# Kernel optimization log

Measured on AMD Instinct MI355X. Metric: run time of the kernel, lower is better.

## Reference

```python
"""Hybrid parallel-head-group backbone block for a diffusion / flow-matching generator.

Four trunk layers. Each layer has a single mixer sub-layer with Hymba-style parallel
head groups: one combined input projection whose columns are partitioned among
  A) chunked spatial-gating MLP (gMLP SGU, bidirectional 128x128 position mixing per head group),
  B) windowed grouped-query attention (+-128 tokens, banded 128-query blocks, learned sink logit,
     2-D axial rotary on latent tokens),
  C) FNet Fourier mixing (real part of 2-D DFT over positions x group channels) + per-group linear map,
each branch multiplied by its own SiLU gate path (Mamba-block style widening), outputs concatenated
and sent through one output projection. Sandwich RMSNorm with adaLN shift/scale/gate from SiLU(c)
(latent) or SiLU(c_ctx) (context prefix). Context tokens share the layer weights, read only context;
latent tokens read context keys/values in the same softmax as their window.

Inputs:  x (BATCH, SEQ, D_MODEL), c (BATCH, D_MODEL), ctx (BATCH, CTX_LEN, D_MODEL), c_ctx (D_MODEL,),
         per-layer parameters stacked on a leading DEPTH axis.
Output:  latent stream (BATCH, SEQ, D_MODEL).
"""
import jax, jax.numpy as jnp
from jax import lax

D_MODEL = 2048
BATCH = 2
SEQ = 8192
DEPTH = 4

CTX_LEN = 256
GRID_W = 64
CHUNK = 128
EPS = 1e-6

A_HEADS = 4
A_DIM = 128
A_WIDTH = A_HEADS * A_DIM
B_HEADS = 8
B_KV_HEADS = 2
HEAD_DIM = 128
B_GROUP = B_HEADS // B_KV_HEADS
B_WIDTH = B_HEADS * HEAD_DIM
B_KV_WIDTH = B_KV_HEADS * HEAD_DIM
WINDOW = 128
ROPE_THETA = 10000.0
ROPE_FREQS = HEAD_DIM // 4
C_GROUPS = 4
C_DIM = 128
C_WIDTH = C_GROUPS * C_DIM

MIX_WIDTH = A_WIDTH + B_WIDTH + C_WIDTH
SPLIT_SIZES = (A_WIDTH, A_WIDTH, A_WIDTH, B_WIDTH, B_KV_WIDTH, B_KV_WIDTH, B_WIDTH, C_WIDTH, C_WIDTH)
IN_COLS = 3 * A_WIDTH + 2 * B_WIDTH + 2 * B_KV_WIDTH + 2 * C_WIDTH
NEG_INF = -1e30


def rmsnorm(x, g):
    xf = x.astype(jnp.float32)
    y = xf * lax.rsqrt(jnp.mean(xf * xf, axis=-1, keepdims=True) + EPS)
    return (y * g.astype(jnp.float32)).astype(x.dtype)


def split_cols(proj):
    idx, acc = [], 0
    for s in SPLIT_SIZES[:-1]:
        acc += s
        idx.append(acc)
    return jnp.split(proj, idx, axis=-1)


def rope_tables(row, col):
    freqs = ROPE_THETA ** (-jnp.arange(ROPE_FREQS, dtype=jnp.float32) / ROPE_FREQS)
    ang = jnp.stack([row.astype(jnp.float32)[:, None] * freqs,
                     col.astype(jnp.float32)[:, None] * freqs], axis=1)
    ang = jnp.broadcast_to(ang[:, :, None, :], (ang.shape[0], 2, 2, ROPE_FREQS))
    ang = ang.reshape(ang.shape[0], HEAD_DIM)
    return jnp.cos(ang), jnp.sin(ang)


def rope_2d(x, cos, sin):
    shp = x.shape
    xf = x.astype(jnp.float32).reshape(*shp[:-1], 2, 2, ROPE_FREQS)
    rot = jnp.stack([-xf[..., 1, :], xf[..., 0, :]], axis=-2).reshape(shp)
    out = xf.reshape(shp) * cos[None, :, None, :] + rot * sin[None, :, None, :]
    return out.astype(x.dtype)


def chunk_gmlp(u, v, g_sgu, w_s, b_s):
    bsz, t, _ = v.shape
    nc = t // CHUNK
    vn = rmsnorm(v, g_sgu).reshape(bsz, nc, CHUNK, A_HEADS, A_DIM)
    mixed = jnp.einsum('hpq,bcqhd->bcphd', w_s, vn) + b_s.T[None, None, :, :, None]
    return u * mixed.reshape(bsz, t, A_WIDTH)


def fourier_mix(xc, w_f, b_f):
    bsz, t, _ = xc.shape
    xg = xc.reshape(bsz, t, C_GROUPS, C_DIM).astype(jnp.float32)
    y = jnp.fft.fft2(xg, axes=(1, 3), norm='ortho').real.astype(xc.dtype)
    y = jnp.einsum('btgc,gcd->btgd', y, w_f) + b_f
    return y.reshape(bsz, t, C_WIDTH)


def sink_column(sink, shape_prefix):
    s = sink.astype(jnp.float32).reshape(B_KV_HEADS, B_GROUP)
    return jnp.broadcast_to(s[:, :, None, None], shape_prefix + (1,))


def window_attention(q, k, v, k_ctx, v_ctx, sink):
    bsz, s, _, dh = q.shape
    nb = s // CHUNK
    scale = dh ** -0.5
    pad = ((0, 0), (CHUNK, CHUNK), (0, 0), (0, 0))
    kp = jnp.pad(k, pad).reshape(bsz, nb + 2, CHUNK, B_KV_HEADS, dh)
    vp = jnp.pad(v, pad).reshape(bsz, nb + 2, CHUNK, B_KV_HEADS, dh)
    kw = jnp.concatenate([kp[:, :-2], kp[:, 1:-1], kp[:, 2:]], axis=2)
    vw = jnp.concatenate([vp[:, :-2], vp[:, 1:-1], vp[:, 2:]], axis=2)
    qb = q.reshape(bsz, nb, CHUNK, B_KV_HEADS, B_GROUP, dh)
    s_loc = jnp.einsum('bnqkgd,bnjkd->bnkgqj', qb, kw).astype(jnp.float32) * scale
    s_ctx = jnp.einsum('bnqkgd,bmkd->bnkgqm', qb, k_ctx).astype(jnp.float32) * scale
    a = jnp.arange(CHUNK)[:, None]
    j = jnp.arange(3 * CHUNK)[None, :]
    blk = jnp.arange(nb)[:, None, None]
    key_pos = blk * CHUNK - CHUNK + j
    mask = (jnp.abs(j - CHUNK - a) <= WINDOW)[None] & (key_pos >= 0) & (key_pos < s)
    s_loc = jnp.where(mask[None, :, None, None], s_loc, NEG_INF)
    sk = sink_column(sink, (bsz, nb, B_KV_HEADS, B_GROUP, CHUNK))
    n_ctx = k_ctx.shape[1]
    p = jax.nn.softmax(jnp.concatenate([sk, s_ctx, s_loc], axis=-1), axis=-1)
    p_ctx = p[..., 1:1 + n_ctx].astype(v.dtype)
    p_loc = p[..., 1 + n_ctx:].astype(v.dtype)
    o = (jnp.einsum('bnkgqm,bmkd->bnqkgd', p_ctx, v_ctx)
         + jnp.einsum('bnkgqj,bnjkd->bnqkgd', p_loc, vw))
    return o.reshape(bsz, s, B_WIDTH)


def context_attention(q, k, v, sink):
    bsz, n, _, dh = q.shape
    qg = q.reshape(bsz, n, B_KV_HEADS, B_GROUP, dh)
    s = jnp.einsum('blkgd,bmkd->bkglm', qg, k).astype(jnp.float32) * (dh ** -0.5)
    sk = sink_column(sink, (bsz, B_KV_HEADS, B_GROUP, n))
    p = jax.nn.softmax(jnp.concatenate([sk, s], axis=-1), axis=-1)[..., 1:].astype(v.dtype)
    o = jnp.einsum('bkglm,bmkd->blkgd', p, v)
    return o.reshape(bsz, n, B_WIDTH)


def mixer_branches(proj, attn_fn, g_sgu, w_s, b_s, w_f, b_f):
    a_u, a_v, a_g, b_q, b_k, b_v, b_g, c_x, c_g = split_cols(proj)
    y_a = chunk_gmlp(jax.nn.gelu(a_u), jax.nn.gelu(a_v), g_sgu, w_s, b_s) * jax.nn.silu(a_g)
    y_b = attn_fn(b_q, b_k, b_v) * jax.nn.silu(b_g)
    y_c = fourier_mix(c_x, w_f, b_f) * jax.nn.silu(c_g)
    return jnp.concatenate([y_a, y_b, y_c], axis=-1)


def heads(t, n_heads):
    return t.reshape(t.shape[0], t.shape[1], n_heads, HEAD_DIM)


def setup_inputs(seed: int = 0) -> dict:
    key = jax.random.key(seed)
    ks = jax.random.split(key, 20)
    nrm = jax.random.normal
    f32 = jnp.float32
    return {
        "x": nrm(ks[0], (BATCH, SEQ, D_MODEL), f32),
        "c": nrm(ks[1], (BATCH, D_MODEL), f32),
        "ctx": nrm(ks[2], (BATCH, CTX_LEN, D_MODEL), f32),
        "c_ctx": nrm(ks[3], (D_MODEL,), f32),
        "w_mod": nrm(ks[4], (DEPTH, D_MODEL, 3 * D_MODEL), f32) * D_MODEL ** -0.5,
        "b_mod": nrm(ks[5], (DEPTH, 3 * D_MODEL), f32) * 0.01,
        "g_pre": 1.0 + 0.01 * nrm(ks[6], (DEPTH, D_MODEL), f32),
        "g_post": 1.0 + 0.01 * nrm(ks[7], (DEPTH, D_MODEL), f32),
        "w_in": nrm(ks[8], (DEPTH, D_MODEL, IN_COLS), f32) * D_MODEL ** -0.5,
        "w_out": nrm(ks[9], (DEPTH, MIX_WIDTH, D_MODEL), f32) * MIX_WIDTH ** -0.5,
        "g_sgu": 1.0 + 0.01 * nrm(ks[10], (DEPTH, A_WIDTH), f32),
        "w_sgu": nrm(ks[11], (DEPTH, A_HEADS, CHUNK, CHUNK), f32) * CHUNK ** -0.5,
        "b_sgu": nrm(ks[12], (DEPTH, A_HEADS, CHUNK), f32) * 0.01,
        "sink": nrm(ks[13], (DEPTH, B_HEADS), f32) * 0.5,
        "w_fourier": nrm(ks[14], (DEPTH, C_GROUPS, C_DIM, C_DIM), f32) * C_DIM ** -0.5,
        "b_fourier": nrm(ks[15], (DEPTH, C_GROUPS, C_DIM), f32) * 0.01,
    }


def reference(x, c, ctx, c_ctx, w_mod, b_mod, g_pre, g_post, w_in, w_out,
              g_sgu, w_sgu, b_sgu, sink, w_fourier, b_fourier):
    s = x.shape[1]
    rows = s // GRID_W
    row = jnp.repeat(jnp.arange(rows), GRID_W)
    col = jnp.tile(jnp.arange(GRID_W), rows)
    cos, sin = rope_tables(row, col)
    silu_c = jax.nn.silu(c)
    silu_cc = jax.nn.silu(c_ctx)

    for l in range(DEPTH):
        last = l == DEPTH - 1
        shift, scale, gate = jnp.split(silu_c @ w_mod[l] + b_mod[l], 3, axis=-1)
        shift_c, scale_c, gate_c = jnp.split(silu_cc @ w_mod[l] + b_mod[l], 3, axis=-1)

        h = rmsnorm(x, g_pre[l]) * (1.0 + scale[:, None]) + shift[:, None]
        h_c = rmsnorm(ctx, g_pre[l]) * (1.0 + scale_c) + shift_c
        proj = h @ w_in[l]
        proj_c = h_c @ w_in[l]

        pc = split_cols(proj_c)
        k_ctx = heads(pc[4], B_KV_HEADS)
        v_ctx = heads(pc[5], B_KV_HEADS)
        sink_l = sink[l]

        def latent_attn(bq, bk, bv):
            q = rope_2d(heads(bq, B_HEADS), cos, sin)
            k = rope_2d(heads(bk, B_KV_HEADS), cos, sin)
            return window_attention(q, k, heads(bv, B_KV_HEADS), k_ctx, v_ctx, sink_l)

        y = mixer_branches(proj, latent_attn, g_sgu[l], w_sgu[l], b_sgu[l],
                           w_fourier[l], b_fourier[l])
        y = rmsnorm(y @ w_out[l], g_post[l])
        x_new = x + gate[:, None] * y

        if not last:
            def ctx_attn(bq, bk, bv):
                return context_attention(heads(bq, B_HEADS), heads(bk, B_KV_HEADS),
                                         heads(bv, B_KV_HEADS), sink_l)

            y_c = mixer_branches(proj_c, ctx_attn, g_sgu[l], w_sgu[l], b_sgu[l],
                                 w_fourier[l], b_fourier[l])
            y_c = rmsnorm(y_c @ w_out[l], g_post[l])
            ctx = ctx + gate_c * y_c
        x = x_new
    return x
```

## Files before the change

kernel.hip:

```cpp
#include <hip/hip_runtime.h>
#include <hip/hip_cooperative_groups.h>
#include <cstdio>
#include <cstdint>
namespace cg = cooperative_groups;

#define LAS __attribute__((address_space(3)))
typedef unsigned short bf16_t;
typedef short bf16x8 __attribute__((ext_vector_type(8)));
typedef short bf16x4 __attribute__((ext_vector_type(4)));
typedef float f32x4 __attribute__((ext_vector_type(4)));
typedef unsigned u32x2 __attribute__((ext_vector_type(2)));
typedef unsigned u32x4 __attribute__((ext_vector_type(4)));

constexpr int DM = 2048, SEQ = 8192, NB = 2, DEPTH = 4, CTXL = 256;
constexpr int MLAT = NB * SEQ;
constexpr int MROWS = MLAT + NB * CTXL;
constexpr int NCOL = 5632;
constexpr int C_AU = 0, C_AV = 512, C_AG = 1024, C_Q = 1536, C_K = 2560, C_V = 2816, C_BG = 3072, C_ZR = 4096, C_CG = 5120;
constexpr float EPS = 1e-6f;
constexpr float QSCALE = 0.08838834764831845f * 1.4426950408889634f;
constexpr float LOG2E = 1.4426950408889634f;

constexpr size_t AL(size_t x) { return (x + 255) & ~(size_t)255; }
constexpr size_t O_WINT = 0;
constexpr size_t O_WOUTT = O_WINT + AL((size_t)DEPTH * NCOL * DM * 2);
constexpr size_t O_WCX = O_WOUTT + AL((size_t)DEPTH * DM * DM * 2);
constexpr size_t O_MTF = O_WCX + AL((size_t)DEPTH * DM * 512 * 2);
constexpr size_t O_MODP = O_MTF + AL((size_t)DEPTH * 1024 * 512 * 2);
constexpr size_t O_MOD = O_MODP + AL((size_t)DEPTH * 32 * 3 * 6144 * 4);
constexpr size_t O_ROPE = O_MOD + AL((size_t)DEPTH * 3 * 6144 * 4);
constexpr size_t O_TWID = O_ROPE + AL((size_t)128 * 32 * 8);
constexpr size_t O_F128 = O_TWID + AL((size_t)8192 * 8);
constexpr size_t O_F64 = O_F128 + AL((size_t)256 * 256 * 2);
constexpr size_t O_DCTX = O_F64 + AL((size_t)64 * 128 * 2);
constexpr size_t O_XC = O_DCTX + AL((size_t)256 * 512 * 2);
constexpr size_t O_HMIX = O_XC + AL((size_t)512 * DM * 4);
constexpr size_t O_PROJ = O_HMIX + AL((size_t)MROWS * DM * 2);
constexpr size_t O_AVT = O_PROJ + AL((size_t)MROWS * NCOL * 2);
constexpr size_t O_VT = O_AVT + AL((size_t)132 * 512 * 128 * 2);
constexpr size_t O_VTC = O_VT + AL((size_t)NB * 2 * 128 * SEQ * 2);
constexpr size_t O_ZT = O_VTC + AL((size_t)NB * 2 * 128 * CTXL * 2);
constexpr size_t O_ZTC = O_ZT + AL((size_t)NB * 512 * 64 * 256 * 2);
constexpr size_t O_BINT = O_ZTC + AL((size_t)NB * 512 * 512 * 2);
constexpr size_t O_YC = O_BINT + AL((size_t)NB * 128 * 512 * 128 * 2);
constexpr size_t O_BAR = O_YC + AL((size_t)512 * DM * 2);
constexpr size_t WS_END = O_BAR + 16384;

struct Params {
    const float *x, *c, *ctx, *c_ctx, *w_mod, *b_mod, *g_pre, *g_post, *w_in, *w_out, *g_sgu, *w_sgu, *b_sgu, *sink, *w_f, *b_f;
    float* out;
    unsigned char* ws;
};

__device__ __forceinline__ Params load_params() {
#if defined(__HIP_DEVICE_COMPILE__)
    auto p = __builtin_amdgcn_kernarg_segment_ptr(); asm volatile("" : "+s"(p));
    return *(const __attribute__((address_space(4))) Params*)p;
#else
    return Params{};
#endif
}
__device__ __forceinline__ int lv(int x) { asm volatile("" : "+v"(x)); return x; }
template <class T> __device__ __forceinline__ T* ls(T* p) { asm volatile("" : "+s"(p)); return p; }
__device__ __forceinline__ unsigned cvt_pk_bf16(float lo, float hi) { unsigned r; asm volatile("v_cvt_pk_bf16_f32 %0, %1, %2" : "=v"(r) : "v"(lo), "v"(hi)); return r; }
__device__ __forceinline__ bf16_t f2bf(float v) { return (bf16_t)(cvt_pk_bf16(v, 0.f) & 0xffffu); }
__device__ __forceinline__ float bf2f(unsigned b) { return __uint_as_float(b << 16); }
__device__ __forceinline__ float bflo(unsigned w) { return __uint_as_float(w << 16); }
__device__ __forceinline__ float bfhi(unsigned w) { return __uint_as_float(w & 0xffff0000u); }
__device__ __forceinline__ float gelu_t(float x) { const float u2 = x * (x * x * (-2.f * 0.7978845608028654f * 0.044715f * 1.4426950408889634f) + (-2.f * 0.7978845608028654f * 1.4426950408889634f)); return x * __builtin_amdgcn_rcpf(1.f + __builtin_amdgcn_exp2f(u2)); }
__device__ __forceinline__ float silu_f(float x) { return x * __builtin_amdgcn_rcpf(1.f + __builtin_amdgcn_exp2f(x * -1.4426950408889634f)); }
__device__ __forceinline__ float wave_sum(float v) {
#pragma unroll
    for (int o = 1; o < 64; o <<= 1) v += __shfl_xor(v, o);
    return v;
}
__device__ __forceinline__ float xor16_max(float x) { auto r = __builtin_amdgcn_permlane16_swap(__float_as_uint(x), __float_as_uint(x), false, false); return fmaxf(__uint_as_float(r[0]), __uint_as_float(r[1])); }
__device__ __forceinline__ float xor32_max(float x) { auto r = __builtin_amdgcn_permlane32_swap(__float_as_uint(x), __float_as_uint(x), false, false); return fmaxf(__uint_as_float(r[0]), __uint_as_float(r[1])); }
__device__ __forceinline__ float xor16_sum(float x) { auto r = __builtin_amdgcn_permlane16_swap(__float_as_uint(x), __float_as_uint(x), false, false); return __uint_as_float(r[0]) + __uint_as_float(r[1]); }
__device__ __forceinline__ float xor32_sum(float x) { auto r = __builtin_amdgcn_permlane32_swap(__float_as_uint(x), __float_as_uint(x), false, false); return __uint_as_float(r[0]) + __uint_as_float(r[1]); }
__device__ __forceinline__ u32x2 pack4(float a, float b, float c, float d) { u32x2 r; r.x = cvt_pk_bf16(a, b); r.y = cvt_pk_bf16(c, d); return r; }

namespace pg8 {
constexpr int BM = 256, BK = 64, HALF = 128, HTB = HALF * BK * 2, STAGE_BYTES = 8 * HTB, NXCD = 8, WGM = 8;
__host__ __device__ __forceinline__ int lds_byte(int r, int c) { const int st = (r >> 4) * 2 + (c >> 5), rr = r & 15, cc = c & 31, ob = rr * 64 + cc * 2; return st * 1024 + (ob ^ (((ob >> 9) & 1) << 5)); }
__host__ __device__ __forceinline__ void stage_rc(int b, int& R, int& C) { const int st = b / 1024, sb = b % 1024, swz = sb ^ (((sb >> 9) & 1) << 5); R = (st >> 1) * 16 + swz / 64; C = (st & 1) * 32 + (swz % 64) / 2; }
__host__ __device__ __forceinline__ int perm32(int rho) { const int n = rho >> 4, i = rho & 15; return 8 * (i >> 2) + 4 * n + (i & 3); }
struct Unit { int pm, pn; };
struct Gemm { const bf16_t* A; const bf16_t* Bt; int K; };

struct SchedBase {
    __device__ __forceinline__ void amap(const Unit& u, const Gemm& g, const char*& base, unsigned& rs, unsigned& hs) const {
        rs = (unsigned)g.K * 2u; hs = (unsigned)HALF * g.K * 2u; base = (const char*)g.A + (size_t)u.pm * BM * g.K * 2;
    }
    __device__ __forceinline__ void bmap(const Unit& u, const Gemm& g, const char*& base, unsigned& rs, unsigned& hs) const {
        rs = (unsigned)g.K * 2u; hs = (unsigned)HALF * g.K * 2u; base = (const char*)g.Bt + (size_t)u.pn * BM * g.K * 2;
    }
};
struct StaticOrder : SchedBase {
    int nM, nN, nwg, G, c;
    __device__ void init(int nM_, int nN_, int G_, int c_) { nM = nM_; nN = nN_; nwg = nM * nN; G = G_; c = c_; }
    __device__ bool next(int i, Unit& u) const {
        const long L = (long)i * G + c; if (L >= nwg) return false;
        int wgid = (int)L; { const int q = nwg / NXCD, r = nwg % NXCD, xcd = wgid % NXCD, off = wgid / NXCD; wgid = (xcd < r ? xcd * (q + 1) : r * (q + 1) + (xcd - r) * q) + off; }
        const int nig = WGM * nN, gid = wgid / nig, fm = gid * WGM, gsz = (nM - fm) < WGM ? (nM - fm) : WGM;
        u.pm = fm + ((wgid % nig) % gsz); u.pn = (wgid % nig) / gsz; return true;
    }
};

template <class Epi, class Sched>
__device__ __forceinline__ void gemm_phase(LAS unsigned char* lds, const Gemm g, const Sched& S, const Epi& E) {
    const int tid = lv(threadIdx.x), wid = __builtin_amdgcn_readfirstlane(tid >> 6), lane = tid & 63, wr = wid >> 2, wc = wid & 3, fr = lane & 15, fq = lane >> 4;
    int K = g.K; asm volatile("" : "+s"(K));
    const int nt = K / BK;
#define PG8_VOFFB(dst, rs) do { const int _t = lv(tid); _Pragma("unroll") for (int _i = 0; _i < 2; ++_i) { int _R, _C; stage_rc(_t * 16 + _i * 8192, _R, _C); const int _Rb = (_R & ~31) + perm32(_R & 31); dst[_i] = (unsigned)_Rb * (rs) + (unsigned)_C * 2u; } } while (0)
#define PG8_VOFFA(dst, rs) do { const int _t = lv(tid); _Pragma("unroll") for (int _i = 0; _i < 2; ++_i) { int _R, _C; stage_rc(_t * 16 + _i * 8192, _R, _C); dst[_i] = (unsigned)_R * (rs) + (unsigned)_C * 2u; } } while (0)
    const size_t kstep = (size_t)(BK * 2);
    const unsigned ldsw = (unsigned)wid * 1024u;
    const int aoff = lds_byte(wr * 64 + fr, fq * 8), boff = lds_byte(wc * 32 + fr, fq * 8);
#define PG8_SA(b, h) (((b) * 2 + (h)) * HTB)
#define PG8_SB(b, h) ((4 + (b) * 2 + (h)) * HTB)
#define PG8_STAGE(bufoff, gbase, voff) do { _Pragma("unroll") for (int _i = 0; _i < 2; ++_i) \
        __builtin_amdgcn_global_load_lds((const unsigned*)((const char*)(gbase) + (voff)[_i]), (LAS unsigned*)(lds + (bufoff) + ldsw + _i * 8192), 16, 0, 0); } while (0)
#define PG8_LDA(dst, b, h) do { _Pragma("unroll") for (int m = 0; m < 4; ++m) _Pragma("unroll") for (int k = 0; k < 2; ++k) dst[m][k] = *(const LAS bf16x8*)(lds + PG8_SA(b, h) + aoff + m * 2048 + k * 1024); } while (0)
#define PG8_LDB(dst, b, h) do { _Pragma("unroll") for (int n = 0; n < 2; ++n) _Pragma("unroll") for (int k = 0; k < 2; ++k) dst[n][k] = *(const LAS bf16x8*)(lds + PG8_SB(b, h) + boff + n * 2048 + k * 1024); } while (0)
#define PG8_MMA(ai, bj, At, Bt) do { __builtin_amdgcn_s_setprio(1); _Pragma("unroll") for (int m = 0; m < 4; ++m) _Pragma("unroll") for (int n = 0; n < 2; ++n) _Pragma("unroll") for (int k = 0; k < 2; ++k) \
        acc[ai][bj][m][n] = __builtin_amdgcn_mfma_f32_16x16x32_bf16(Bt[n][k], At[m][k], acc[ai][bj][m][n], 0, 0, 0); __builtin_amdgcn_s_setprio(0); } while (0)
#define PG8_WAIT_V(n) asm volatile("s_waitcnt vmcnt(" #n ")" ::: "memory")
#define PG8_WAIT_L(n) asm volatile("s_waitcnt lgkmcnt(" #n ")" ::: "memory")
#define PG8_BAR __builtin_amdgcn_s_barrier()
// ... 348 lines not shown
    __syncthreads();
#pragma unroll
    for (int i = 0; i < 4; ++i) { const int n = (tid >> 3) + 64 * i, kc = tid & 7;
      int sc = n;
      if (perm) { const int p = (nd0 + n) & 127; sc = (n & ~63) + (qk_dperm(p) & 63); }
      const LAS float* s = scr + (kc * 8) * 257 + sc;
      u32x4 o; o.x = cvt_pk_bf16(s[0], s[257]); o.y = cvt_pk_bf16(s[2 * 257], s[3 * 257]); o.z = cvt_pk_bf16(s[4 * 257], s[5 * 257]); o.w = cvt_pk_bf16(s[6 * 257], s[7 * 257]);
      *(u32x4*)(dst + (size_t)(nd0 + n) * DM + k0 + kc * 8) = o; }
    __syncthreads();
}

__device__ __forceinline__ void phase0a(const Params& P_unused, LAS unsigned char* lds, int G) {
    const Params P = load_params(); (void)P_unused;
    unsigned char* ws = ls(P.ws);
    bf16_t* WinT = (bf16_t*)(ws + O_WINT); bf16_t* WoutT = (bf16_t*)(ws + O_WOUTT); bf16_t* Wcx = (bf16_t*)(ws + O_WCX); bf16_t* MTf = (bf16_t*)(ws + O_MTF);
    float* modp = (float*)(ws + O_MODP); float2* rope = (float2*)(ws + O_ROPE); float2* twid = (float2*)(ws + O_TWID);
    bf16_t* F128 = (bf16_t*)(ws + O_F128); bf16_t* F64 = (bf16_t*)(ws + O_F64); bf16_t* Dctx = (bf16_t*)(ws + O_DCTX);
    LAS float* scr = (LAS float*)lds;
    const int tid = lv(threadIdx.x), bid = blockIdx.x;
    for (int task = bid; task < 384; task += G) {
        const int l = task / 96, s = (task / 3) & 31, nc = task % 3;
        __syncthreads();
        if (tid < 192) { const int r = tid >> 6, kk = tid & 63; const float v = (r < 2) ? P.c[r * DM + s * 64 + kk] : P.c_ctx[s * 64 + kk]; scr[r * 64 + kk] = silu_f(v); }
        __syncthreads();
        const int n = nc * 2048 + tid * 4;
        f32x4 a0 = {0, 0, 0, 0}, a1 = {0, 0, 0, 0}, a2 = {0, 0, 0, 0};
        const float* wp = P.w_mod + ((size_t)l * DM + s * 64) * 6144 + n;
#pragma unroll 16
        for (int kk = 0; kk < 64; ++kk) { const f32x4 w = *(const f32x4*)(wp + (size_t)kk * 6144); a0 += w * scr[kk]; a1 += w * scr[64 + kk]; a2 += w * scr[128 + kk]; }
        float* op = modp + ((size_t)(l * 32 + s) * 3) * 6144 + n;
        *(f32x4*)(op) = a0; *(f32x4*)(op + 6144) = a1; *(f32x4*)(op + 2 * 6144) = a2;
    }
    __syncthreads();
    for (int task = bid; task < DEPTH * 18 * 32; task += G) {
        const int l = task / (18 * 32), r = task % (18 * 32), nb = r >> 5, kt = r & 31;
        const int nd0 = nb < 16 ? nb * 256 : (5120 + (nb - 16) * 256);
        const int scol0 = nb < 16 ? nd0 : nd0 - 512;
        const bool perm = (nd0 >= C_Q && nd0 < C_V);
        transpose_blk(P.w_in + (size_t)l * DM * 5120, 5120, scol0, WinT + (size_t)l * NCOL * DM, kt * 64, nd0, perm, scr);
    }
    for (int task = bid; task < DEPTH * 8 * 32; task += G) {
        const int l = task >> 8, r = task & 255, nb = r >> 5, kt = r & 31;
        transpose_blk(P.w_out + (size_t)l * DM * DM, DM, nb * 256, WoutT + (size_t)l * DM * DM, kt * 64, nb * 256, false, scr);
    }
    if (tid < 128) { const float a = (float)tid * (1.f / 64.f); scr[tid] = cospif(a); scr[128 + tid] = sinpif(a); }
    __syncthreads();
    const size_t gt = (size_t)bid * 512 + tid, GT = (size_t)G * 512;
    for (size_t e = gt; e < (size_t)DEPTH * DM * 128; e += GT) {
        const size_t lk = e >> 7; const int j4 = (int)(e & 127) * 4;
        const f32x4 v = *(const f32x4*)(P.w_in + lk * 5120 + 4096 + j4);
        *(u32x2*)(Wcx + lk * 512 + j4) = pack4(v[0], v[1], v[2], v[3]);
    }
    for (size_t e = gt; e < (size_t)DEPTH * 1024 * 512; e += GT) {
        const int col = (int)(e & 511), row = (int)((e >> 9) & 1023), l = (int)(e >> 19);
        const int ri = row >> 9, g = (row >> 7) & 3, d = row & 127, g2 = col >> 7, c = col & 127;
        float v = 0.f;
        if (g == g2) {
            const float* wf = P.w_f + ((size_t)(l * 4 + g) * 128) * 128 + d;
            float s = 0.f;
            const LAS float* tb = scr + ri * 128;
#pragma unroll 8
            for (int c2 = 0; c2 < 128; ++c2) s += tb[(c * c2) & 127] * wf[(size_t)c2 * 128];
            v = s * (1.f / 1024.f);
        }
        MTf[e] = f2bf(v);
    }
    for (size_t e = gt; e < 128 * 32; e += GT) { const int pos = (int)(e >> 5), f = (int)(e & 31);
        const float fr = powf(10000.f, -(float)f / 32.f); const float ang = (float)pos * fr; float sn, cs; sincosf(ang, &sn, &cs); rope[e] = make_float2(cs, sn); }
    for (size_t e = gt; e < 8192; e += GT) { const float a = (float)e * (1.f / 4096.f); twid[e] = make_float2(cospif(a), sinpif(a)); }
    for (size_t e = gt; e < 256 * 256; e += GT) { const int n = (int)(e >> 8), kk = (int)(e & 255); const int ro = n >> 7, k1 = n & 127, rin = kk >> 7, t1 = kk & 127;
        const float a = (float)((k1 * t1) & 127) * (1.f / 64.f); const float cs = cospif(a), sn = sinpif(a);
        const float v = ro == 0 ? (rin == 0 ? cs : -sn) : (rin == 0 ? sn : cs); F128[e] = f2bf(v); }
    for (size_t e = gt; e < 64 * 128; e += GT) { const int k2 = (int)(e >> 7), kk = (int)(e & 127); const int rin = kk >> 6, t2 = kk & 63;
        const float a = (float)((k2 * t2) & 63) * (1.f / 32.f); F64[e] = f2bf(rin == 0 ? cospif(a) : -sinpif(a)); }
    for (size_t e = gt; e < 256 * 512; e += GT) { const int k = (int)(e >> 9), kk = (int)(e & 511); const int rin = kk >> 8, t = kk & 255;
        const float a = (float)((k * t) & 255) * (1.f / 128.f); Dctx[e] = f2bf((rin == 0 ? cospif(a) : -sinpif(a)) * 5.656854249492381f); }
}

__device__ __forceinline__ void row_phase(const Params& P_unused, int layer, int G) {
    const Params P = load_params(); (void)P_unused;
    unsigned char* ws = ls(P.ws);
    const float* mod = (const float*)(ws + O_MOD);
    float* XC = (float*)(ws + O_XC);
    bf16_t* H = (bf16_t*)(ws + O_HMIX);
    const bf16_t* Y = (const bf16_t*)(ws + O_PROJ); const bf16_t* Yc = (const bf16_t*)(ws + O_YC);
    const int tid = lv(threadIdx.x);
    const int lane = tid & 63, gw = blockIdx.x * 8 + (tid >> 6), NGW = G * 8;
    const int nrows = layer == DEPTH ? MLAT : MROWS;
    const float* xlat = layer <= 1 ? P.x : P.out; const float* xctx = layer <= 1 ? P.ctx : XC;
    f32x4 vn[8]; u32x2 yn[8];
    if (gw < nrows) {
        const float* xin = gw < MLAT ? xlat + (size_t)gw * DM : xctx + (size_t)(gw - MLAT) * DM;
#pragma unroll
        for (int j = 0; j < 8; ++j) vn[j] = *(const f32x4*)(xin + lane * 4 + 256 * j);
        if (layer >= 1) {
            { const bf16_t* yr = gw < MLAT ? Y + (size_t)gw * DM : Yc + (size_t)(gw - MLAT) * DM;
#pragma unroll
            for (int j = 0; j < 8; ++j) yn[j] = *(const u32x2*)(yr + lane * 4 + 256 * j); }
        }
    }
    for (int row = gw; row < nrows; row += NGW) {
        const bool lat = row < MLAT; const int mr = lat ? (row >> 13) : 2;
        float* xout = lat ? P.out + (size_t)row * DM : XC + (size_t)(row - MLAT) * DM;
        f32x4 v[8]; u32x2 yw[8];
#pragma unroll
        for (int j = 0; j < 8; ++j) { v[j] = vn[j]; yw[j] = yn[j]; }
        const int nr = row + NGW;
        if (nr < nrows) {
            const float* xin = nr < MLAT ? xlat + (size_t)nr * DM : xctx + (size_t)(nr - MLAT) * DM;
#pragma unroll
            for (int j = 0; j < 8; ++j) vn[j] = *(const f32x4*)(xin + lane * 4 + 256 * j);
            if (layer >= 1) {
                { const bf16_t* yr = nr < MLAT ? Y + (size_t)nr * DM : Yc + (size_t)(nr - MLAT) * DM;
#pragma unroll
                for (int j = 0; j < 8; ++j) yn[j] = *(const u32x2*)(yr + lane * 4 + 256 * j); }
            }
        }
        if (layer >= 1) {
            const float* mg = mod + ((size_t)(layer - 1) * 3 + mr) * 6144 + 4096;
            const float* gp = P.g_post + (size_t)(layer - 1) * DM;
            f32x4 y[8]; float ss = 0.f;
#pragma unroll
            for (int j = 0; j < 8; ++j) { const u32x2 w = yw[j];
                y[j] = (f32x4){bflo(w.x), bfhi(w.x), bflo(w.y), bfhi(w.y)}; ss += y[j][0] * y[j][0] + y[j][1] * y[j][1] + y[j][2] * y[j][2] + y[j][3] * y[j][3]; }
            const float rinv = rsqrtf(wave_sum(ss) * (1.f / DM) + EPS);
#pragma unroll
            for (int j = 0; j < 8; ++j) { const f32x4 g4 = *(const f32x4*)(mg + lane * 4 + 256 * j), p4 = *(const f32x4*)(gp + lane * 4 + 256 * j);
                v[j] = v[j] + g4 * (y[j] * rinv * p4);
                *(f32x4*)(xout + lane * 4 + 256 * j) = v[j]; }
        }
        if (layer < DEPTH) {
            float ss = 0.f;
#pragma unroll
            for (int j = 0; j < 8; ++j) ss += v[j][0] * v[j][0] + v[j][1] * v[j][1] + v[j][2] * v[j][2] + v[j][3] * v[j][3];
            const float rinv = rsqrtf(wave_sum(ss) * (1.f / DM) + EPS);
            const float* msh = mod + ((size_t)layer * 3 + mr) * 6144; const float* msc = msh + 2048;
            const float* gp = P.g_pre + (size_t)layer * DM;
#pragma unroll
            for (int j = 0; j < 8; ++j) { const f32x4 sh = *(const f32x4*)(msh + lane * 4 + 256 * j), sc = *(const f32x4*)(msc + lane * 4 + 256 * j), g4 = *(const f32x4*)(gp + lane * 4 + 256 * j);
                const f32x4 h = (v[j] * rinv * g4) * (sc + 1.f) + sh;
                *(u32x2*)(H + (size_t)row * DM + lane * 4 + 256 * j) = pack4(h[0], h[1], h[2], h[3]); }
        }
    }
}

__device__ __forceinline__ void attn_task(const Params& P_unused, int layer, int task, LAS unsigned char* lds) {
    const Params P = load_params(); (void)P_unused;
    unsigned char* ws = ls(P.ws);
    const bf16_t* PROJ = (const bf16_t*)(ws + O_PROJ);
    const bf16_t* VT = (const bf16_t*)(ws + O_VT); const bf16_t* VTc = (const bf16_t*)(ws + O_VTC);
    bf16_t* MIX = (bf16_t*)(ws + O_HMIX);
    const int tid = lv(threadIdx.x);
    const int lane = tid & 63, w = __builtin_amdgcn_readfirstlane(tid >> 6), fr = lane & 15, fq = lane >> 4;
    int b, blk, kvh, pair; bool isctx;
    if (task < 512) { isctx = false; b = task >> 8; const int rem = task & 255; blk = rem >> 2; kvh = (rem >> 1) & 1; pair = rem & 1; }
    else { isctx = true; const int t = task - 512; b = t >> 3; blk = (t >> 2) & 1; kvh = (t >> 1) & 1; pair = t & 1; }
    const int head = kvh * 4 + pair * 2 + (w >> 2);
    const int a0 = (w & 3) * 32;
    const size_t qrow0 = (isctx ? (size_t)MLAT + b * CTXL : (size_t)b * SEQ) + blk * 128 + a0;
    bf16x8 qf[2][4];
#pragma unroll
    for (int u = 0; u < 2; ++u)
#pragma unroll
        for (int c = 0; c < 4; ++c) qf[u][c] = *(const bf16x8*)(PROJ + (qrow0 + u * 16 + fr) * NCOL + C_Q + head * 128 + c * 32 + fq * 8);
    u32x2 gws[2][8];
#pragma unroll
    for (int u = 0; u < 2; ++u)
#pragma unroll
        for (int dt = 0; dt < 8; ++dt) gws[u][dt] = *(const u32x2*)(PROJ + (qrow0 + u * 16 + fr) * NCOL + C_BG + head * 128 + dt * 16 + 4 * fq);
    float mrun[2], lrun[2];
    const float sk = P.sink[layer * 8 + head] * LOG2E;
    mrun[0] = mrun[1] = sk; lrun[0] = lrun[1] = 1.f;
    f32x4 o[8][2];
#pragma unroll
    for (int dt = 0; dt < 8; ++dt) { o[dt][0] = (f32x4){0, 0, 0, 0}; o[dt][1] = (f32x4){0, 0, 0, 0}; }
    const int nprev = (!isctx && blk > 0) ? 4 : 0, nnext = (!isctx && blk < 63) ? 4 : 0;
    const int T = isctx ? 8 : 12 + nprev + nnext;
    const int lkey = tid >> 4, lkc = (tid & 15) ^ (((lkey >> 3) << 2) | (lkey & 3));
    const unsigned koff = (unsigned)(lkey * NCOL + lkc * 8) * 2u;
    const int ld = tid >> 2, lvc = (tid & 3) ^ ((ld >> 2) & 3);
    const unsigned voff_c = (unsigned)(ld * CTXL + lvc * 8) * 2u, voff_s = (unsigned)(ld * SEQ + lvc * 8) * 2u;
    const char* kctx = (const char*)(PROJ + ((size_t)MLAT + b * CTXL) * NCOL + C_K + kvh * 128);
    const char* klat = (const char*)(PROJ + ((size_t)b * SEQ) * NCOL + C_K + kvh * 128);
    const char* vctx = (const char*)(VTc + (size_t)(b * 2 + kvh) * 128 * CTXL);
    const char* vlat = (const char*)(VT + (size_t)(b * 2 + kvh) * 128 * SEQ);
#define ATT_ISSUE(tt) do { int _t = (tt) < T ? (tt) : T - 1; const char* _kp; const char* _vp; unsigned _vo; \
        if (_t < 8) { _kp = kctx + (size_t)(_t * 32) * NCOL * 2; _vp = vctx + _t * 64; _vo = voff_c; } \
        else { const int _r = _t - 8, _seg = _r < nprev ? 0 : (_r < nprev + 4 ? 1 : 2), _st = _seg == 0 ? _r : (_seg == 1 ? _r - nprev : _r - nprev - 4); \
               const int _kb = (blk - 1 + _seg) * 128 + _st * 32; _kp = klat + (size_t)_kb * NCOL * 2; _vp = vlat + _kb * 2; _vo = voff_s; } \
        LAS unsigned char* _dst = lds + ((tt) & 7) * 16384 + w * 1024; \
        __builtin_amdgcn_global_load_lds((const unsigned*)(_kp + koff), (LAS unsigned*)(_dst), 16, 0, 0); \
        __builtin_amdgcn_global_load_lds((const unsigned*)(_vp + _vo), (LAS unsigned*)(_dst + 8192), 16, 0, 0); } while (0)
    ATT_ISSUE(0); ATT_ISSUE(1); ATT_ISSUE(2); ATT_ISSUE(3); ATT_ISSUE(4); ATT_ISSUE(5); ATT_ISSUE(6);
    const int kfo = (8 * (fr >> 2) + (fr & 3)) * 256, vfo = fr * 64 + ((fq ^ ((fr >> 2) & 3)) * 16);
    for (int t = 0; t < T; ++t) {
        asm volatile("s_waitcnt vmcnt(12) lgkmcnt(0)" ::: "memory");
        __builtin_amdgcn_s_barrier();
        asm volatile("" ::: "memory");
        ATT_ISSUE(t + 7);
        int mtype = 0, st = 0;
        if (t >= 8) { const int r = t - 8; if (r < nprev) { mtype = 1; st = r; } else if (r >= nprev + 4) { mtype = 2; st = r - nprev - 4; } }
        const int k0 = st * 32;
        if (mtype == 1 && k0 + 31 < a0) continue;
        if (mtype == 2 && k0 > a0 + 31) continue;
        const LAS unsigned char* kb = lds + (t & 7) * 16384; const LAS unsigned char* vb = kb + 8192;
        f32x4 s[2][2];
#pragma unroll
        for (int u = 0; u < 2; ++u) { s[u][0] = (f32x4){0, 0, 0, 0}; s[u][1] = (f32x4){0, 0, 0, 0}; }
#pragma unroll
        for (int v = 0; v < 2; ++v)
#pragma unroll
            for (int c = 0; c < 4; ++c) {
                const bf16x8 ka = *(const LAS bf16x8*)(kb + kfo + v * 1024 + (((c * 4 + fq) ^ fr) * 16));
                s[0][v] = __builtin_amdgcn_mfma_f32_16x16x32_bf16(ka, qf[0][c], s[0][v], 0, 0, 0);
                s[1][v] = __builtin_amdgcn_mfma_f32_16x16x32_bf16(ka, qf[1][c], s[1][v], 0, 0, 0);
            }
        bf16x8 pb[2];
#pragma unroll
        for (int u = 0; u < 2; ++u) {
            if (mtype == 1) {
                asm volatile("" ::: "memory");
                const int a = a0 + u * 16 + fr - k0 - 8 * fq;
#pragma unroll
                for (int v = 0; v < 2; ++v)
#pragma unroll
                    for (int r = 0; r < 4; ++r) { if (4 * v + r < a) s[u][v][r] = -1e30f; }
            } else if (mtype == 2) {
                asm volatile("" ::: "memory");
                const int a = a0 + u * 16 + fr - k0 - 8 * fq;
#pragma unroll
                for (int v = 0; v < 2; ++v)
#pragma unroll
                    for (int r = 0; r < 4; ++r) { if (4 * v + r > a) s[u][v][r] = -1e30f; }
            }
            float mx = fmaxf(fmaxf(fmaxf(s[u][0][0], s[u][0][1]), fmaxf(s[u][0][2], s[u][0][3])), fmaxf(fmaxf(s[u][1][0], s[u][1][1]), fmaxf(s[u][1][2], s[u][1][3])));
            mx = xor16_max(mx); mx = xor32_max(mx);
            const float mn = fmaxf(mrun[u], mx);
            const float alpha = __builtin_amdgcn_exp2f(mrun[u] - mn);
            float p[8]; float ps = 0.f;
#pragma unroll
            for (int v = 0; v < 2; ++v)
#pragma unroll
                for (int r = 0; r < 4; ++r) { p[v * 4 + r] = __builtin_amdgcn_exp2f(s[u][v][r] - mn); ps += p[v * 4 + r]; }
            ps = xor16_sum(ps); ps = xor32_sum(ps);
            lrun[u] = lrun[u] * alpha + ps;
            if (__any(mn > mrun[u])) {
#pragma unroll
                for (int dt = 0; dt < 8; ++dt) o[dt][u] = o[dt][u] * alpha;
            }
            mrun[u] = mn;
            u32x4 pk; pk.x = cvt_pk_bf16(p[0], p[1]); pk.y = cvt_pk_bf16(p[2], p[3]); pk.z = cvt_pk_bf16(p[4], p[5]); pk.w = cvt_pk_bf16(p[6], p[7]);
            pb[u] = __builtin_bit_cast(bf16x8, pk);
        }
#pragma unroll
        for (int dt = 0; dt < 8; ++dt) {
            const bf16x8 va = *(const LAS bf16x8*)(vb + dt * 1024 + vfo);
            o[dt][0] = __builtin_amdgcn_mfma_f32_16x16x32_bf16(va, pb[0], o[dt][0], 0, 0, 0);
            o[dt][1] = __builtin_amdgcn_mfma_f32_16x16x32_bf16(va, pb[1], o[dt][1], 0, 0, 0);
        }
    }
    asm volatile("s_waitcnt vmcnt(0) lgkmcnt(0)" ::: "memory");
    __builtin_amdgcn_s_barrier();
    asm volatile("" ::: "memory");
#undef ATT_ISSUE
#pragma unroll
    for (int u = 0; u < 2; ++u) {
        const float inv = 1.f / lrun[u];
        const size_t row = qrow0 + u * 16 + fr;
#pragma unroll
        for (int dt = 0; dt < 8; ++dt) {
            const int d0 = head * 128 + dt * 16 + 4 * fq;
            const u32x2 gw = gws[u][dt];
            const f32x4 ov = o[dt][u] * inv;
            *(u32x2*)(MIX + row * DM + 512 + d0) = pack4(ov[0] * bflo(gw.x), ov[1] * bfhi(gw.x), ov[2] * bflo(gw.y), ov[3] * bfhi(gw.y));
        }
    }
}

constexpr int GM_PART = 131072, GM_RQ = GM_PART + 32 * 128 * 4, LDS_TOTAL = GM_RQ + 512;
__device__ __forceinline__ void gmlp_task(const Params& P_unused, int layer, int chunk, LAS unsigned char* lds) {
    const Params P = load_params(); (void)P_unused;
    unsigned char* ws = ls(P.ws);
    const bf16_t* PROJ = (const bf16_t*)(ws + O_PROJ); const bf16_t* avT = (const bf16_t*)(ws + O_AVT) + (size_t)chunk * 512 * 128;
    bf16_t* MIX = (bf16_t*)(ws + O_HMIX);
    LAS float* part = (LAS float*)(lds + GM_PART);
    LAS float* rq = (LAS float*)(lds + GM_RQ);
    const int tid = lv(threadIdx.x), lane = tid & 63, w = __builtin_amdgcn_readfirstlane(tid >> 6), fr = lane & 15, fq = lane >> 4;
    __syncthreads();
    const int myc = (tid & 15) ^ ((tid >> 4) & 15);
    { const char* src = (const char*)avT + (size_t)(tid >> 4) * 256 + myc * 16;
#pragma unroll
      for (int i = 0; i < 16; ++i) __builtin_amdgcn_global_load_lds((const unsigned*)(src + (size_t)i * 32 * 256), (LAS unsigned*)(lds + i * 8192 + w * 1024), 16, 0, 0); }
    const int p = 16 * w + fr; const size_t row = (size_t)chunk * 128 + p;
    f32x4 wsn[8]; u32x2 uun[8], ggn[8];
#define GM_LOAD(h) do { const float* _wsr = P.w_sgu + (((size_t)layer * 4 + (h)) * 128 + p) * 128; \
        _Pragma("unroll") for (int c = 0; c < 4; ++c) { wsn[2 * c] = *(const f32x4*)(_wsr + c * 32 + 8 * fq); wsn[2 * c + 1] = *(const f32x4*)(_wsr + c * 32 + 8 * fq + 4); } \
        _Pragma("unroll") for (int dt = 0; dt < 8; ++dt) { const int _col = (h) * 128 + dt * 16 + 4 * fq; uun[dt] = *(const u32x2*)(PROJ + row * NCOL + C_AU + _col); ggn[dt] = *(const u32x2*)(PROJ + row * NCOL + C_AG + _col); } } while (0)
    GM_LOAD(0);
// ... 290 lines not shown
```

Before: 3.297 ms.

## Store intermediate latent residual stream in bf16 and hoist attention K offsets

The residual stream between layers is now kept in a bf16 scratch buffer, which aliases the workspace region used for precomputed weights. Intermediate layers read and write this buffer, and fp32 is written to the output only after the final layer. This halves residual read/write traffic in the row phase, at the cost of rounding the residual to bf16 on every layer, which can lose accuracy. Separately, the attention loop precomputes the swizzled LDS K offsets and seeds each MFMA chain from a zero constant instead of clearing the accumulators explicitly.

```diff
diff --git a/kernel.hip b/kernel.hip
--- a/kernel.hip
+++ b/kernel.hip
@@ -24,10 +24,7 @@
 constexpr size_t AL(size_t x) { return (x + 255) & ~(size_t)255; }
 constexpr size_t O_WINT = 0;
 constexpr size_t O_WOUTT = O_WINT + AL((size_t)DEPTH * NCOL * DM * 2);
-constexpr size_t O_WCX = O_WOUTT + AL((size_t)DEPTH * DM * DM * 2);
-constexpr size_t O_MTF = O_WCX + AL((size_t)DEPTH * DM * 512 * 2);
-constexpr size_t O_MODP = O_MTF + AL((size_t)DEPTH * 1024 * 512 * 2);
-constexpr size_t O_MOD = O_MODP + AL((size_t)DEPTH * 32 * 3 * 6144 * 4);
+constexpr size_t O_MOD = O_WOUTT + AL((size_t)DEPTH * DM * DM * 2);
 constexpr size_t O_ROPE = O_MOD + AL((size_t)DEPTH * 3 * 6144 * 4);
 constexpr size_t O_TWID = O_ROPE + AL((size_t)128 * 32 * 8);
 constexpr size_t O_F128 = O_TWID + AL((size_t)8192 * 8);
@@ -44,7 +41,12 @@
 constexpr size_t O_BINT = O_ZTC + AL((size_t)NB * 512 * 512 * 2);
 constexpr size_t O_YC = O_BINT + AL((size_t)NB * 128 * 512 * 128 * 2);
 constexpr size_t O_BAR = O_YC + AL((size_t)512 * DM * 2);
-constexpr size_t WS_END = O_BAR + 16384;
+constexpr size_t O_WCX = O_BAR + 16384;
+constexpr size_t O_MTF = O_WCX + AL((size_t)DEPTH * DM * 512 * 2);
+constexpr size_t O_MODP = O_MTF + AL((size_t)DEPTH * 1024 * 512 * 2);
+constexpr size_t O_P0END = O_MODP + AL((size_t)DEPTH * 32 * 3 * 6144 * 4);
+constexpr size_t O_XB = O_WCX;
+constexpr size_t WS_END = (O_XB + (size_t)MLAT * DM * 2 > O_P0END) ? O_XB + (size_t)MLAT * DM * 2 : O_P0END;
 
 struct Params {
     const float *x, *c, *ctx, *c_ctx, *w_mod, *b_mod, *g_pre, *g_post, *w_in, *w_out, *g_sgu, *w_sgu, *b_sgu, *sink, *w_f, *b_f;
@@ -559,40 +561,34 @@
     unsigned char* ws = ls(P.ws);
     const float* mod = (const float*)(ws + O_MOD);
     float* XC = (float*)(ws + O_XC);
+    bf16_t* XB = (bf16_t*)(ws + O_XB);
     bf16_t* H = (bf16_t*)(ws + O_HMIX);
     const bf16_t* Y = (const bf16_t*)(ws + O_PROJ); const bf16_t* Yc = (const bf16_t*)(ws + O_YC);
     const int tid = lv(threadIdx.x);
     const int lane = tid & 63, gw = blockIdx.x * 8 + (tid >> 6), NGW = G * 8;
     const int nrows = layer == DEPTH ? MLAT : MROWS;
-    const float* xlat = layer <= 1 ? P.x : P.out; const float* xctx = layer <= 1 ? P.ctx : XC;
-    f32x4 vn[8]; u32x2 yn[8];
-    if (gw < nrows) {
-        const float* xin = gw < MLAT ? xlat + (size_t)gw * DM : xctx + (size_t)(gw - MLAT) * DM;
-#pragma unroll
-        for (int j = 0; j < 8; ++j) vn[j] = *(const f32x4*)(xin + lane * 4 + 256 * j);
-        if (layer >= 1) {
-            { const bf16_t* yr = gw < MLAT ? Y + (size_t)gw * DM : Yc + (size_t)(gw - MLAT) * DM;
-#pragma unroll
-            for (int j = 0; j < 8; ++j) yn[j] = *(const u32x2*)(yr + lane * 4 + 256 * j); }
-        }
-    }
+    const bool xb_src = layer >= 2;
+    const float* xctx = layer <= 1 ? P.ctx : XC;
+    f32x4 vn[8]; u32x2 yn[8], xn[8];
+#define ROW_LOAD(r) do { const int _r = (r); \
+        if (_r < MLAT && xb_src) { _Pragma("unroll") for (int j = 0; j < 8; ++j) xn[j] = *(const u32x2*)(XB + (size_t)_r * DM + lane * 4 + 256 * j); } \
+        else { const float* _x = _r < MLAT ? P.x + (size_t)_r * DM : xctx + (size_t)(_r - MLAT) * DM; _Pragma("unroll") for (int j = 0; j < 8; ++j) vn[j] = *(const f32x4*)(_x + lane * 4 + 256 * j); } \
+        if (layer >= 1) { const bf16_t* _y = _r < MLAT ? Y + (size_t)_r * DM : Yc + (size_t)(_r - MLAT) * DM; _Pragma("unroll") for (int j = 0; j < 8; ++j) yn[j] = *(const u32x2*)(_y + lane * 4 + 256 * j); } } while (0)
+    if (gw < nrows) ROW_LOAD(gw);
     for (int row = gw; row < nrows; row += NGW) {
         const bool lat = row < MLAT; const int mr = lat ? (row >> 13) : 2;
-        float* xout = lat ? P.out + (size_t)row * DM : XC + (size_t)(row - MLAT) * DM;
         f32x4 v[8]; u32x2 yw[8];
-#pragma unroll
-        for (int j = 0; j < 8; ++j) { v[j] = vn[j]; yw[j] = yn[j]; }
+        if (lat && xb_src) {
+#pragma unroll
+            for (int j = 0; j < 8; ++j) v[j] = (f32x4){bflo(xn[j].x), bfhi(xn[j].x), bflo(xn[j].y), bfhi(xn[j].y)};
+        } else {
+#pragma unroll
+            for (int j = 0; j < 8; ++j) v[j] = vn[j];
+        }
+#pragma unroll
+        for (int j = 0; j < 8; ++j) yw[j] = yn[j];
         const int nr = row + NGW;
-        if (nr < nrows) {
-            const float* xin = nr < MLAT ? xlat + (size_t)nr * DM : xctx + (size_t)(nr - MLAT) * DM;
-#pragma unroll
-            for (int j = 0; j < 8; ++j) vn[j] = *(const f32x4*)(xin + lane * 4 + 256 * j);
-            if (layer >= 1) {
-                { const bf16_t* yr = nr < MLAT ? Y + (size_t)nr * DM : Yc + (size_t)(nr - MLAT) * DM;
-#pragma unroll
-                for (int j = 0; j < 8; ++j) yn[j] = *(const u32x2*)(yr + lane * 4 + 256 * j); }
-            }
-        }
+        if (nr < nrows) ROW_LOAD(nr);
         if (layer >= 1) {
             const float* mg = mod + ((size_t)(layer - 1) * 3 + mr) * 6144 + 4096;
             const float* gp = P.g_post + (size_t)(layer - 1) * DM;
@@ -603,8 +599,17 @@
             const float rinv = rsqrtf(wave_sum(ss) * (1.f / DM) + EPS);
 #pragma unroll
             for (int j = 0; j < 8; ++j) { const f32x4 g4 = *(const f32x4*)(mg + lane * 4 + 256 * j), p4 = *(const f32x4*)(gp + lane * 4 + 256 * j);
-                v[j] = v[j] + g4 * (y[j] * rinv * p4);
-                *(f32x4*)(xout + lane * 4 + 256 * j) = v[j]; }
+                v[j] = v[j] + g4 * (y[j] * rinv * p4); }
+            if (!lat) {
+#pragma unroll
+                for (int j = 0; j < 8; ++j) *(f32x4*)(XC + (size_t)(row - MLAT) * DM + lane * 4 + 256 * j) = v[j];
+            } else if (layer == DEPTH) {
+#pragma unroll
+                for (int j = 0; j < 8; ++j) *(f32x4*)(P.out + (size_t)row * DM + lane * 4 + 256 * j) = v[j];
+            } else {
+#pragma unroll
+                for (int j = 0; j < 8; ++j) *(u32x2*)(XB + (size_t)row * DM + lane * 4 + 256 * j) = pack4(v[j][0], v[j][1], v[j][2], v[j][3]);
+            }
         }
         if (layer < DEPTH) {
             float ss = 0.f;
@@ -619,6 +624,7 @@
                 *(u32x2*)(H + (size_t)row * DM + lane * 4 + 256 * j) = pack4(h[0], h[1], h[2], h[3]); }
         }
     }
+#undef ROW_LOAD
 }
 
 __device__ __forceinline__ void attn_task(const Params& P_unused, int layer, int task, LAS unsigned char* lds) {
@@ -670,6 +676,10 @@
         __builtin_amdgcn_global_load_lds((const unsigned*)(_vp + _vo), (LAS unsigned*)(_dst + 8192), 16, 0, 0); } while (0)
     ATT_ISSUE(0); ATT_ISSUE(1); ATT_ISSUE(2); ATT_ISSUE(3); ATT_ISSUE(4); ATT_ISSUE(5); ATT_ISSUE(6);
     const int kfo = (8 * (fr >> 2) + (fr & 3)) * 256, vfo = fr * 64 + ((fq ^ ((fr >> 2) & 3)) * 16);
+    int kofs[4];
+#pragma unroll
+    for (int c = 0; c < 4; ++c) kofs[c] = kfo + (((c * 4 + fq) ^ fr) * 16);
+    const f32x4 zero4 = {0.f, 0.f, 0.f, 0.f};
     for (int t = 0; t < T; ++t) {
         asm volatile("s_waitcnt vmcnt(12) lgkmcnt(0)" ::: "memory");
         __builtin_amdgcn_s_barrier();
@@ -683,14 +693,12 @@
         const LAS unsigned char* kb = lds + (t & 7) * 16384; const LAS unsigned char* vb = kb + 8192;
         f32x4 s[2][2];
 #pragma unroll
-        for (int u = 0; u < 2; ++u) { s[u][0] = (f32x4){0, 0, 0, 0}; s[u][1] = (f32x4){0, 0, 0, 0}; }
-#pragma unroll
         for (int v = 0; v < 2; ++v)
 #pragma unroll
             for (int c = 0; c < 4; ++c) {
-                const bf16x8 ka = *(const LAS bf16x8*)(kb + kfo + v * 1024 + (((c * 4 + fq) ^ fr) * 16));
-                s[0][v] = __builtin_amdgcn_mfma_f32_16x16x32_bf16(ka, qf[0][c], s[0][v], 0, 0, 0);
-                s[1][v] = __builtin_amdgcn_mfma_f32_16x16x32_bf16(ka, qf[1][c], s[1][v], 0, 0, 0);
+                const bf16x8 ka = *(const LAS bf16x8*)(kb + kofs[c] + v * 1024);
+                s[0][v] = __builtin_amdgcn_mfma_f32_16x16x32_bf16(ka, qf[0][c], c == 0 ? zero4 : s[0][v], 0, 0, 0);
+                s[1][v] = __builtin_amdgcn_mfma_f32_16x16x32_bf16(ka, qf[1][c], c == 0 ? zero4 : s[1][v], 0, 0, 0);
             }
         bf16x8 pb[2];
 #pragma unroll
```

Measured after the change: 3.243 ms. No clear change (-1.6%).
